# Optimization experiments

Hardware: AMD Instinct MI355X
Metric: run time of the kernel (lower is better)

## Reference

```python
import jax
import jax.numpy as jnp
from jax import lax

D_MODEL = 1024
BATCH = 4
SEQ = 4096
DEPTH = 2

N_EVEN = (DEPTH + 1) // 2
N_ODD = DEPTH // 2
D_FF = 2816
RMS_EPS = 1e-6
MIX_WIDTH = D_MODEL
GMLP_WIDTH = MIX_WIDTH // 2
GMLP_GROUPS = 4
GMLP_GROUP_DIM = GMLP_WIDTH // GMLP_GROUPS
GMLP_CHUNK = 128
MOBA_WIDTH = MIX_WIDTH - GMLP_WIDTH
MOBA_HEAD_DIM = 128
MOBA_HEADS = MOBA_WIDTH // MOBA_HEAD_DIM
MOBA_BLOCK = 256
MOBA_TOPK = 3
MOBA_Q_CHUNK = 64
ROPE_THETA = 500000.0
ROT_DIM = MOBA_HEAD_DIM // 4
HYB_IN_WIDTH = 2 * GMLP_WIDTH + 3 * MOBA_WIDTH
CONV_WIDTH = 3
CONV_DIM = D_MODEL
NEG_INF = -1e30


def rms_norm(x, g):
    xf = x.astype(jnp.float32)
    y = xf * lax.rsqrt(jnp.mean(xf * xf, axis=-1, keepdims=True) + RMS_EPS)
    return (y * g.astype(jnp.float32)).astype(x.dtype)


def swiglu(x, w_gate, w_up, w_down):
    return (jax.nn.silu(x @ w_gate) * (x @ w_up)) @ w_down


def partial_rotary(x, positions):
    half = ROT_DIM // 2
    inv_freq = ROPE_THETA ** (-jnp.arange(half, dtype=jnp.float32) / half)
    ang = positions.astype(jnp.float32)[..., None] * inv_freq
    cos = jnp.cos(ang)[:, :, None, :]
    sin = jnp.sin(ang)[:, :, None, :]
    xf = x.astype(jnp.float32)
    x1, x2, rest = xf[..., :half], xf[..., half:ROT_DIM], xf[..., ROT_DIM:]
    out = jnp.concatenate([x1 * cos - x2 * sin, x2 * cos + x1 * sin, rest], axis=-1)
    return out.astype(x.dtype)


def chunked_gmlp(u, v, v_norm, w_s, b_s):
    bsz, seq, _ = u.shape
    v = rms_norm(v, v_norm)
    v = v.reshape(bsz, seq // GMLP_CHUNK, GMLP_CHUNK, GMLP_GROUPS, GMLP_GROUP_DIM)
    causal = jnp.tril(jnp.ones((GMLP_CHUNK, GMLP_CHUNK), dtype=bool))
    w = jnp.where(causal, w_s, 0)
    mixed = jnp.einsum('gts,bnsgc->bntgc', w, v) + b_s.T[:, :, None]
    return u * mixed.reshape(bsz, seq, GMLP_WIDTH)


def moba_attention(q, k, v):
    bsz, seq, nh, hd = q.shape
    seq_p = -(-seq // MOBA_BLOCK) * MOBA_BLOCK
    pad = ((0, 0), (0, seq_p - seq), (0, 0), (0, 0))
    q, k, v = [jnp.pad(t, pad).transpose(0, 2, 1, 3) for t in (q, k, v)]
    nb = seq_p // MOBA_BLOCK
    k_blk = k.reshape(bsz, nh, nb, MOBA_BLOCK, hd)
    v_blk = v.reshape(bsz, nh, nb, MOBA_BLOCK, hd)
    k_mean = jnp.mean(k_blk.astype(jnp.float32), axis=3)
    n_sel = min(MOBA_TOPK, nb - 1)
    scale = hd ** -0.5
    nq = seq_p // MOBA_Q_CHUNK
    q_chunks = q.reshape(bsz, nh, nq, MOBA_Q_CHUNK, hd).transpose(2, 0, 1, 3, 4)
    gather_blocks = jax.vmap(jax.vmap(lambda blk, ix: blk[ix]))

    def one_chunk(args):
        qc, ci = args
        q0 = ci * MOBA_Q_CHUNK
        qblk = q0 // MOBA_BLOCK
        qpos = q0 + jnp.arange(MOBA_Q_CHUNK)
        qf = qc.astype(jnp.float32)
        k_own = lax.dynamic_index_in_dim(k_blk, qblk, axis=2, keepdims=False).astype(jnp.float32)
        v_own = lax.dynamic_index_in_dim(v_blk, qblk, axis=2, keepdims=False).astype(jnp.float32)
        kpos = qblk * MOBA_BLOCK + jnp.arange(MOBA_BLOCK)
        s_own = jnp.einsum('bhqd,bhkd->bhqk', qf, k_own) * scale
        s_own = jnp.where(kpos[None, :] <= qpos[:, None], s_own, NEG_INF)
        if n_sel > 0:
            gate = jnp.einsum('bhqd,bhnd->bhqn', qf, k_mean)
            gate = jnp.where(jnp.arange(nb) < qblk, gate, NEG_INF)
            _, sel = lax.top_k(gate, n_sel)
            valid = sel < qblk
            k_sel = gather_blocks(k_blk, sel).astype(jnp.float32)
            v_sel = gather_blocks(v_blk, sel).astype(jnp.float32)
            s_sel = jnp.einsum('bhqd,bhqnkd->bhqnk', qf, k_sel) * scale
            s_sel = jnp.where(valid[..., None], s_sel, NEG_INF)
            s_sel = s_sel.reshape(bsz, nh, MOBA_Q_CHUNK, n_sel * MOBA_BLOCK)
            p = jax.nn.softmax(jnp.concatenate([s_sel, s_own], axis=-1), axis=-1)
            p_sel = p[..., :n_sel * MOBA_BLOCK].reshape(bsz, nh, MOBA_Q_CHUNK, n_sel, MOBA_BLOCK)
            p_own = p[..., n_sel * MOBA_BLOCK:]
            out = (jnp.einsum('bhqnk,bhqnkd->bhqd', p_sel, v_sel)
                   + jnp.einsum('bhqk,bhkd->bhqd', p_own, v_own))
        else:
            p_own = jax.nn.softmax(s_own, axis=-1)
            out = jnp.einsum('bhqk,bhkd->bhqd', p_own, v_own)
        return out.astype(qc.dtype)

    out = lax.map(one_chunk, (q_chunks, jnp.arange(nq)))
    out = out.transpose(1, 0, 3, 2, 4).reshape(bsz, seq_p, nh, hd)[:, :seq]
    return out.reshape(bsz, seq, nh * hd)


def hybrid_ab_mixer(h, positions, w_in, v_norm, w_s, b_s, w_out):
    bsz, seq, _ = h.shape
    proj = h @ w_in
    cuts = [GMLP_WIDTH, 2 * GMLP_WIDTH, 2 * GMLP_WIDTH + MOBA_WIDTH, 2 * GMLP_WIDTH + 2 * MOBA_WIDTH]
    u, v_g, q, k, v = jnp.split(proj, cuts, axis=-1)
    a_out = chunked_gmlp(jax.nn.gelu(u), jax.nn.gelu(v_g), v_norm, w_s, b_s)
    heads = (bsz, seq, MOBA_HEADS, MOBA_HEAD_DIM)
    q = partial_rotary(q.reshape(heads), positions)
    k = partial_rotary(k.reshape(heads), positions)
    b_out = moba_attention(q, k, v.reshape(heads))
    return jnp.concatenate([a_out, b_out], axis=-1) @ w_out


def short_conv_mixer(h, w_in, conv_w, w_out):
    proj = h @ w_in
    b_gate, c_gate, xin = jnp.split(proj, 3, axis=-1)
    z = c_gate * xin
    y = lax.conv_general_dilated(z, conv_w[:, None, :], window_strides=(1,),
                                 padding=[(CONV_WIDTH - 1, 0)],
                                 dimension_numbers=('NWC', 'WIO', 'NWC'),
                                 feature_group_count=CONV_DIM)
    return (b_gate * y) @ w_out


def setup_inputs(seed: int = 0) -> dict:
    key = jax.random.key(seed)
    ks = jax.random.split(key, 16)

    def nrm(k, shape, fan_in):
        return jax.random.normal(k, shape, jnp.float32) * (fan_in ** -0.5)

    def gain(k, shape):
        return 1.0 + 0.02 * jax.random.normal(k, shape, jnp.float32)

    return {
        'x': jax.random.normal(ks[0], (BATCH, SEQ, D_MODEL), jnp.float32),
        'positions': jnp.broadcast_to(jnp.arange(SEQ, dtype=jnp.int32)[None, :], (BATCH, SEQ)),
        'ffn_norm': gain(ks[1], (DEPTH, 2, D_MODEL)),
        'ffn_w_gate': nrm(ks[2], (DEPTH, 2, D_MODEL, D_FF), D_MODEL),
        'ffn_w_up': nrm(ks[3], (DEPTH, 2, D_MODEL, D_FF), D_MODEL),
        'ffn_w_down': nrm(ks[4], (DEPTH, 2, D_FF, D_MODEL), D_FF),
        'mix_norm': gain(ks[5], (DEPTH, D_MODEL)),
        'hyb_w_in': nrm(ks[6], (N_EVEN, D_MODEL, HYB_IN_WIDTH), D_MODEL),
        'gmlp_v_norm': gain(ks[7], (N_EVEN, GMLP_WIDTH)),
        'gmlp_w_s': nrm(ks[8], (N_EVEN, GMLP_GROUPS, GMLP_CHUNK, GMLP_CHUNK), GMLP_CHUNK),
        'gmlp_b_s': 1.0 + 0.1 * jax.random.normal(ks[9], (N_EVEN, GMLP_GROUPS, GMLP_CHUNK), jnp.float32),
        'hyb_w_out': nrm(ks[10], (N_EVEN, MIX_WIDTH, D_MODEL), MIX_WIDTH),
        'conv_w_in': nrm(ks[11], (N_ODD, D_MODEL, 3 * CONV_DIM), D_MODEL),
        'conv_w': nrm(ks[12], (N_ODD, CONV_WIDTH, CONV_DIM), CONV_WIDTH),
        'conv_w_out': nrm(ks[13], (N_ODD, CONV_DIM, D_MODEL), CONV_DIM),
        'final_norm': gain(ks[14], (D_MODEL,)),
    }


def reference(x, positions, ffn_norm, ffn_w_gate, ffn_w_up, ffn_w_down, mix_norm,
              hyb_w_in, gmlp_v_norm, gmlp_w_s, gmlp_b_s, hyb_w_out,
              conv_w_in, conv_w, conv_w_out, final_norm):
    for layer in range(DEPTH):
        x = x + 0.5 * swiglu(rms_norm(x, ffn_norm[layer, 0]), ffn_w_gate[layer, 0],
                             ffn_w_up[layer, 0], ffn_w_down[layer, 0])
        h = rms_norm(x, mix_norm[layer])
        i = layer // 2
        if layer % 2 == 0:
            x = x + hybrid_ab_mixer(h, positions, hyb_w_in[i], gmlp_v_norm[i], gmlp_w_s[i],
                                    gmlp_b_s[i], hyb_w_out[i])
        else:
            x = x + short_conv_mixer(h, conv_w_in[i], conv_w[i], conv_w_out[i])
        x = x + 0.5 * swiglu(rms_norm(x, ffn_norm[layer, 1]), ffn_w_gate[layer, 1],
                             ffn_w_up[layer, 1], ffn_w_down[layer, 1])
    return rms_norm(x, final_norm)
```

## Files before the change

kernel.hip:

```cpp
#include <hip/hip_runtime.h>
#include <hip/hip_cooperative_groups.h>
#include <cstdio>
#include <cstdint>
#include <cmath>
namespace cg = cooperative_groups;

namespace pg8 {
#define PG8_LAS __attribute__((address_space(3)))
typedef unsigned short bf16_t;
typedef short bf16x8 __attribute__((ext_vector_type(8)));
typedef float f32x4 __attribute__((ext_vector_type(4)));
typedef unsigned u32x4 __attribute__((ext_vector_type(4)));
constexpr int BM = 256, BK = 64, HALF = 128, HTB = HALF * BK * 2  , STAGE_BYTES = 8 * HTB, NXCD = 8, WGM = 8;

__host__ __device__ __forceinline__ int lds_byte(int r, int c) { const int st = (r >> 4) * 2 + (c >> 5), rr = r & 15, cc = c & 31, ob = rr * 64 + cc * 2; return st * 1024 + (ob ^ (((ob >> 9) & 1) << 5)); }
__host__ __device__ __forceinline__ void stage_rc(int b, int& R, int& C) { const int st = b / 1024, sb = b % 1024, swz = sb ^ (((sb >> 9) & 1) << 5); R = (st >> 1) * 16 + swz / 64; C = (st & 1) * 32 + (swz % 64) / 2; }
__host__ __device__ __forceinline__ int perm32(int rho) { const int n = rho >> 4, i = rho & 15; return 8 * (i >> 2) + 4 * n + (i & 3); }

struct Unit { int pm, pn; };
struct Gemm { const bf16_t* A; const bf16_t* Bt; int M, N, K; };

struct StaticOrder {
    int nM, nN, nwg, G, c;
    __host__ __device__ void init(int M, int N, int G_, int c_) { nM = M / BM; nN = N / BM; nwg = nM * nN; G = G_; c = c_; }
    __host__ __device__ bool next(int i, Unit& u) const {
        const long L = (long)i * G + c; if (L >= nwg) return false;
        int wgid = (int)L; { const int q = nwg / NXCD, r = nwg % NXCD, xcd = wgid % NXCD, off = wgid / NXCD; wgid = (xcd < r ? xcd * (q + 1) : r * (q + 1) + (xcd - r) * q) + off; }
        const int nig = WGM * nN, gid = wgid / nig, fm = gid * WGM, gsz = (nM - fm) < WGM ? (nM - fm) : WGM;
        u.pm = fm + ((wgid % nig) % gsz); u.pn = (wgid % nig) / gsz; return true;
    }
    __device__ __forceinline__ void a_ready(const Unit&) const {}
    __device__ __forceinline__ void done(const Unit&) const {}
};
__device__ __forceinline__ unsigned cvt_pk_bf16(float lo, float hi) { unsigned r; asm volatile("v_cvt_pk_bf16_f32 %0, %1, %2" : "=v"(r) : "v"(lo), "v"(hi)); return r; }
typedef unsigned u32x2 __attribute__((ext_vector_type(2)));
constexpr float RMS_EPS_ = 1e-6f;
__device__ __forceinline__ float ssq_sum16(const float* ssq, int row) { const f32x4* p = (const f32x4*)(ssq + (size_t)row * 16); const f32x4 a = (p[0] + p[1]) + (p[2] + p[3]); return (a[0] + a[1]) + (a[2] + a[3]); }
__device__ __forceinline__ float rstd_row(const float* ssq, int row, float invn) { return __builtin_amdgcn_rsqf(ssq_sum16(ssq, row) * invn + RMS_EPS_); }
__device__ __forceinline__ float sigmoid_fast(float x) { return __builtin_amdgcn_rcpf(1.0f + __builtin_amdgcn_exp2f(-1.4426950408889634f * x)); }
__device__ __forceinline__ float gelu_tanh(float x) { const float y = 0.7978845608028654f * (x + 0.044715f * x * x * x); return x * sigmoid_fast(2.0f * y); }

__device__ __forceinline__ void rstd8(const float* ssq, int row0, int fq, float invn, float (&rs)[2][4]) {
    f32x4 part[2][4];
#pragma unroll
    for (int ai = 0; ai < 2; ++ai)
#pragma unroll
        for (int m = 0; m < 4; ++m) part[ai][m] = *(const f32x4*)(ssq + (size_t)(row0 + ai * HALF + m * 16) * 16 + 4 * fq);
#pragma unroll
    for (int ai = 0; ai < 2; ++ai)
#pragma unroll
        for (int m = 0; m < 4; ++m) { float t = (part[ai][m][0] + part[ai][m][1]) + (part[ai][m][2] + part[ai][m][3]); t += __shfl_xor(t, 16); t += __shfl_xor(t, 32);
            rs[ai][m] = __builtin_amdgcn_rsqf(t * invn + RMS_EPS_); }
}
struct EpiSwiGLU {
    static constexpr bool PERM = true, AFTER_DRAIN = false;
    bf16_t* O; const float* ssq;
    __device__ __forceinline__ void operator()(const f32x4 (&acc)[2][2][4][2], const Unit& u, int wr, int wc, int fr, int fq) const {
        const int row0 = u.pm * BM + wr * 64 + fr, col0 = u.pn * 128 + wc * 32 + 8 * fq;
        float rsv[2][4]; rstd8(ssq, row0, fq, 1.0f / 1024.0f, rsv);
#pragma unroll
        for (int ai = 0; ai < 2; ++ai)
#pragma unroll
            for (int m = 0; m < 4; ++m) { const int row = row0 + ai * HALF + m * 16; const float rs = rsv[ai][m];
                float h[8];
#pragma unroll
                for (int n = 0; n < 2; ++n)
#pragma unroll
                    for (int i = 0; i < 4; ++i) { const float g = acc[ai][0][m][n][i] * rs, up = acc[ai][1][m][n][i] * rs; h[4 * n + i] = g * sigmoid_fast(g) * up; }
                u32x4 w; w.x = cvt_pk_bf16(h[0], h[1]); w.y = cvt_pk_bf16(h[2], h[3]); w.z = cvt_pk_bf16(h[4], h[5]); w.w = cvt_pk_bf16(h[6], h[7]);
                *(u32x4*)(O + (size_t)row * 2816 + col0) = w; }
    }
};
struct EpiResid {
    static constexpr bool PERM = false, AFTER_DRAIN = false;
    bf16_t* XB; float* ssq_out; float scale;
    __device__ __forceinline__ void operator()(const f32x4 (&acc)[2][2][4][2], const Unit& u, int wr, int wc, int fr, int fq) const {
        const int row0 = u.pm * BM + wr * 64 + fr, col0 = u.pn * BM + wc * 32 + 4 * fq;
#pragma unroll
        for (int ai = 0; ai < 2; ++ai) {
            u32x2 b[4][2][2];
#pragma unroll
            for (int m = 0; m < 4; ++m)
#pragma unroll
                for (int bj = 0; bj < 2; ++bj)
#pragma unroll
                    for (int n = 0; n < 2; ++n) b[m][bj][n] = *(const u32x2*)(XB + (size_t)(row0 + ai * HALF + m * 16) * 1024 + col0 + bj * HALF + n * 16);
#pragma unroll
            for (int m = 0; m < 4; ++m) { const int row = row0 + ai * HALF + m * 16; float ss = 0.f;
#pragma unroll
                for (int bj = 0; bj < 2; ++bj)
#pragma unroll
                    for (int n = 0; n < 2; ++n) { const size_t off = (size_t)row * 1024 + col0 + bj * HALF + n * 16; const u32x2 bb = b[m][bj][n];
                        f32x4 v; v[0] = __builtin_bit_cast(float, bb.x << 16); v[1] = __builtin_bit_cast(float, bb.x & 0xffff0000u); v[2] = __builtin_bit_cast(float, bb.y << 16); v[3] = __builtin_bit_cast(float, bb.y & 0xffff0000u);
                        v = v + acc[ai][bj][m][n] * scale;
                        u32x2 w; w.x = cvt_pk_bf16(v[0], v[1]); w.y = cvt_pk_bf16(v[2], v[3]); *(u32x2*)(XB + off) = w;
                        ss += (v[0] * v[0] + v[1] * v[1]) + (v[2] * v[2] + v[3] * v[3]); }
                ss += __shfl_xor(ss, 16); ss += __shfl_xor(ss, 32);
                if (fq == 0) ssq_out[(size_t)row * 16 + u.pn * 4 + wc] = ss; }
            asm volatile("" ::: "memory"); }
    }
};
struct EpiHybIn {
    static constexpr bool PERM = false, AFTER_DRAIN = false;
    bf16_t *U, *VG, *Q, *K, *V; const float* ssq; float* ssqv; float* ksum; const float* rope;
    __device__ __forceinline__ void operator()(const f32x4 (&acc)[2][2][4][2], const Unit& u, int wr, int wc, int fr, int fq) const {
        const int row0 = u.pm * BM + wr * 64 + fr, type = u.pn >> 1, cb = (u.pn & 1) * 256 + wc * 32 + 4 * fq;
        bf16_t* dst = type == 0 ? U : type == 1 ? VG : type == 2 ? Q : type == 3 ? K : V;
        float rsv[2][4]; rstd8(ssq, row0, fq, 1.0f / 1024.0f, rsv);
        f32x4 ks[2][2];
#pragma unroll
        for (int bj = 0; bj < 2; ++bj)
#pragma unroll
            for (int n = 0; n < 2; ++n) ks[bj][n] = (f32x4){0.f, 0.f, 0.f, 0.f};
#pragma unroll
        for (int ai = 0; ai < 2; ++ai)
#pragma unroll
            for (int m = 0; m < 4; ++m) { const int row = row0 + ai * HALF + m * 16; const float rs = rsv[ai][m];
                f32x4 v[2][2];
#pragma unroll
                for (int bj = 0; bj < 2; ++bj)
#pragma unroll
                    for (int n = 0; n < 2; ++n) v[bj][n] = acc[ai][bj][m][n] * rs;
                if (type <= 1) { float ss = 0.f;
#pragma unroll
                    for (int bj = 0; bj < 2; ++bj)
#pragma unroll
                        for (int n = 0; n < 2; ++n)
#pragma unroll
                            for (int i = 0; i < 4; ++i) { const float g = gelu_tanh(v[bj][n][i]); v[bj][n][i] = g; ss += g * g; }
                    if (type == 1) { ss += __shfl_xor(ss, 16); ss += __shfl_xor(ss, 32); if (fq == 0) ssqv[(size_t)row * 8 + (u.pn & 1) * 4 + wc] = ss; } }
                if ((type == 2 || type == 3) && wc == 0) {
                    const f32x4 c4 = *(const f32x4*)(rope + (size_t)row * 32 + 4 * fq), s4 = *(const f32x4*)(rope + (size_t)row * 32 + 16 + 4 * fq);
#pragma unroll
                    for (int bj = 0; bj < 2; ++bj) { const f32x4 x1 = v[bj][0], x2 = v[bj][1]; v[bj][0] = x1 * c4 - x2 * s4; v[bj][1] = x2 * c4 + x1 * s4; } }
                if (type == 3) {
#pragma unroll
                    for (int bj = 0; bj < 2; ++bj)
#pragma unroll
                        for (int n = 0; n < 2; ++n) ks[bj][n] += v[bj][n]; }
#pragma unroll
                for (int bj = 0; bj < 2; ++bj)
#pragma unroll
                    for (int n = 0; n < 2; ++n) { u32x2 w; w.x = cvt_pk_bf16(v[bj][n][0], v[bj][n][1]); w.y = cvt_pk_bf16(v[bj][n][2], v[bj][n][3]);
                        if (type <= 1) *(u32x2*)(dst + (size_t)row * 512 + cb + bj * HALF + n * 16) = w;
                        else *(u32x2*)(dst + ((size_t)((row >> 12) * 4 + (u.pn & 1) * 2 + bj) * 4096 + (row & 4095)) * 128 + wc * 32 + 4 * fq + n * 16) = w;   } }
        if (type == 3) {
#pragma unroll
            for (int bj = 0; bj < 2; ++bj)
#pragma unroll
                for (int n = 0; n < 2; ++n)
#pragma unroll
                    for (int i = 0; i < 4; ++i) { float s = ks[bj][n][i]; s += __shfl_xor(s, 1); s += __shfl_xor(s, 2); s += __shfl_xor(s, 4); s += __shfl_xor(s, 8);
                        if (fr == 0) ksum[(size_t)(u.pm * 2 + wr) * 512 + cb + bj * HALF + n * 16 + i] = s; } }
    }
};
struct EpiConvIn {
    static constexpr bool PERM = true, AFTER_DRAIN = false;
    bf16_t *BG, *Z; const float* ssq;
    __device__ __forceinline__ void operator()(const f32x4 (&acc)[2][2][4][2], const Unit& u, int wr, int wc, int fr, int fq) const {
        const int row0 = u.pm * BM + wr * 64 + fr;
        float rsv[2][4]; rstd8(ssq, row0, fq, 1.0f / 1024.0f, rsv);
#pragma unroll
        for (int ai = 0; ai < 2; ++ai)
#pragma unroll
            for (int m = 0; m < 4; ++m) { const int row = row0 + ai * HALF + m * 16; const float rs = rsv[ai][m];
                if (u.pn < 4) {
#pragma unroll
                    for (int bj = 0; bj < 2; ++bj) { const f32x4 a = acc[ai][bj][m][0] * rs, b = acc[ai][bj][m][1] * rs;
                        u32x4 w; w.x = cvt_pk_bf16(a[0], a[1]); w.y = cvt_pk_bf16(a[2], a[3]); w.z = cvt_pk_bf16(b[0], b[1]); w.w = cvt_pk_bf16(b[2], b[3]);
                        *(u32x4*)(BG + (size_t)row * 1024 + u.pn * 256 + bj * HALF + wc * 32 + 8 * fq) = w; }
                } else { const float r2 = rs * rs; const f32x4 a = acc[ai][0][m][0] * acc[ai][1][m][0] * r2, b = acc[ai][0][m][1] * acc[ai][1][m][1] * r2;
                    u32x4 w; w.x = cvt_pk_bf16(a[0], a[1]); w.y = cvt_pk_bf16(a[2], a[3]); w.z = cvt_pk_bf16(b[0], b[1]); w.w = cvt_pk_bf16(b[2], b[3]);
                    *(u32x4*)(Z + (size_t)row * 1024 + (u.pn - 4) * 128 + wc * 32 + 8 * fq) = w; } }
    }
};
template <class Epi, class Sched, bool ALIGN_EPI = false, bool SP2 = false>
__device__ __forceinline__ void gemm_phase(PG8_LAS unsigned char* lds, const Gemm g, const Sched& S, const Epi& E, const int wave_s) {
    unsigned ones_o = ~0u; asm volatile("" : "+s"(ones_o)); const int tid_o = (int)__builtin_amdgcn_mbcnt_hi(ones_o, __builtin_amdgcn_mbcnt_lo(ones_o, 0u)) | (wave_s << 6);
    const int tid = tid_o, wid = __builtin_amdgcn_readfirstlane(tid >> 6), lane = tid & 63, wr = wid >> 2, wc = wid & 3, fr = lane & 15, fq = lane >> 4;
    const int K = g.K, nt = K / BK;
    unsigned voffA[2], voffB[2];
#pragma unroll
    for (int i = 0; i < 2; ++i) { int R, C; stage_rc(tid * 16 + i * 8192, R, C); const int Rb = Epi::PERM ? ((R & ~31) + perm32(R & 31)) : R;
        voffA[i] = (unsigned)(R * K + C) * 2u; voffB[i] = (unsigned)(Rb * K + C) * 2u; }
    const size_t kstep = (size_t)(BK * 2);
    const size_t hstep = (size_t)HALF * K * 2;
    const size_t tstep = 2 * hstep;
    const unsigned ldsw = (unsigned)wid * 1024u;
    const int aoff = lds_byte(wr * 64 + fr, fq * 8), boff = lds_byte(wc * 32 + fr, fq * 8);
#define PG8_SA(b, h) (((b) * 2 + (h)) * HTB)
#define PG8_SB(b, h) ((4 + (b) * 2 + (h)) * HTB)
#define PG8_STAGE(bufoff, gbase, voff) do { _Pragma("unroll") for (int _i = 0; _i < 2; ++_i) \
        __builtin_amdgcn_global_load_lds((const unsigned*)((const char*)(gbase) + (voff)[_i]), (PG8_LAS unsigned*)(lds + (bufoff) + ldsw + _i * 8192), 16, 0, 0); } while (0)
#define PG8_LDA(dst, b, h) do { _Pragma("unroll") for (int m = 0; m < 4; ++m) _Pragma("unroll") for (int k = 0; k < 2; ++k) dst[m][k] = *(const PG8_LAS bf16x8*)(lds + PG8_SA(b, h) + aoff + m * 2048 + k * 1024); } while (0)
// ... 39 lines not shown
            const char* a1 = cA + (size_t)(t + 1) * kstep;
            const char* a2 = last ? nA : cA + (size_t)(t + 2) * kstep; const char* b2 = last ? nB : cB + (size_t)(t + 2) * kstep;
            const char* a3 = a2 + kstep; const char* b3 = b2 + kstep;
            if (last && has_next) S.a_ready(nxt);
            if constexpr (SP2) {
            PG8_LDB(B0, 0, 0); PG8_LDB(B1, 0, 1); PG8_SCHED; PG8_LDA(At, 0, 0); PG8_STAGE(PG8_SA(1, 1), a1 + hstep, voffA);
            PG8_WAIT_V(8); PG8_WAIT_L(0); PG8_BAR; PG8_MMA(0, 0, At, B0); PG8_MMA(0, 1, At, B1); PG8_BAR; PG8_SCHED;
            PG8_LDA(At, 0, 1); PG8_STAGE(PG8_SB(0, 0), b2, voffB); PG8_STAGE(PG8_SB(0, 1), b2 + hstep, voffB); PG8_STAGE(PG8_SA(0, 0), a2, voffA);
            PG8_WAIT_V(8); PG8_WAIT_L(0); PG8_BAR; PG8_MMA(1, 0, At, B0); PG8_MMA(1, 1, At, B1); PG8_BAR; PG8_SCHED;
            PG8_LDB(B0, 1, 0); PG8_LDB(B1, 1, 1); PG8_SCHED; PG8_LDA(At, 1, 0); PG8_STAGE(PG8_SA(0, 1), a2 + hstep, voffA);
            PG8_WAIT_V(8); PG8_WAIT_L(0); PG8_BAR; PG8_MMA(0, 0, At, B0); PG8_MMA(0, 1, At, B1); PG8_BAR; PG8_SCHED;
            PG8_LDA(At, 1, 1); PG8_STAGE(PG8_SB(1, 0), b3, voffB); PG8_STAGE(PG8_SB(1, 1), b3 + hstep, voffB); PG8_STAGE(PG8_SA(1, 0), a3, voffA);
            PG8_WAIT_V(8); PG8_WAIT_L(0); PG8_BAR; PG8_MMA(1, 0, At, B0); PG8_MMA(1, 1, At, B1); PG8_BAR; PG8_SCHED;
            } else {
            PG8_LDB(B0, 0, 0); PG8_SCHED; PG8_LDA(At, 0, 0); PG8_STAGE(PG8_SA(1, 1), a1 + hstep, voffA);
            PG8_WAIT_L(8); PG8_BAR; PG8_WAIT_L(0); PG8_MMA(0, 0, At, B0); PG8_BAR; PG8_SCHED;
            PG8_LDB(B1, 0, 1); PG8_STAGE(PG8_SB(0, 0), b2, voffB);
            PG8_BAR; PG8_WAIT_L(0); PG8_MMA(0, 1, At, B1); PG8_BAR;
            PG8_LDA(At, 0, 1); PG8_STAGE(PG8_SA(0, 0), a2, voffA);
            PG8_BAR; PG8_WAIT_L(0); PG8_MMA(1, 0, At, B0); PG8_BAR; PG8_SCHED;
            PG8_STAGE(PG8_SB(0, 1), b2 + hstep, voffB);
            PG8_WAIT_V(6); PG8_BAR; PG8_MMA(1, 1, At, B1); PG8_BAR;
            PG8_LDB(B0, 1, 0); PG8_SCHED; PG8_LDA(At, 1, 0); PG8_STAGE(PG8_SA(0, 1), a2 + hstep, voffA);
            PG8_WAIT_L(8); PG8_BAR; PG8_WAIT_L(0); PG8_MMA(0, 0, At, B0); PG8_BAR; PG8_SCHED;
            PG8_LDB(B1, 1, 1); PG8_STAGE(PG8_SB(1, 0), b3, voffB);
            PG8_BAR; PG8_WAIT_L(0); PG8_MMA(0, 1, At, B1); PG8_BAR;
            PG8_LDA(At, 1, 1); PG8_STAGE(PG8_SA(1, 0), a3, voffA);
            PG8_BAR; PG8_WAIT_L(0); PG8_MMA(1, 0, At, B0); PG8_BAR; PG8_SCHED;
            PG8_STAGE(PG8_SB(1, 1), b3 + hstep, voffB);
            PG8_WAIT_V(6); PG8_BAR; PG8_MMA(1, 1, At, B1); PG8_BAR;
            }
        }
        if constexpr (ALIGN_EPI) { if (wr == 0) PG8_BAR; }
        if constexpr (!Epi::AFTER_DRAIN) { E(acc, cur, wr, wc, fr, fq); S.done(cur); }
        if (!has_next) break;
#pragma unroll
        for (int a = 0; a < 2; ++a)
#pragma unroll
            for (int b = 0; b < 2; ++b)
#pragma unroll
                for (int m = 0; m < 4; ++m)
#pragma unroll
                    for (int n = 0; n < 2; ++n) acc[a][b][m][n] = (f32x4){0.f, 0.f, 0.f, 0.f};
        cur = nxt; cA = nA; cB = nB; ++ui;
        if constexpr (ALIGN_EPI) { if (wr == 1) PG8_BAR; }
    }
    PG8_WAIT_V(0);
    if constexpr (!ALIGN_EPI) { if (wr == 0) PG8_BAR; }
    PG8_BAR;
    if constexpr (Epi::AFTER_DRAIN) { E.fused(acc, cur, wr, wc, fr, fq, lds, wid, lane); S.done(cur); }
#undef PG8_SA
#undef PG8_SB
#undef PG8_STAGE
#undef PG8_LDA
#undef PG8_LDB
#undef PG8_MMA
#undef PG8_WAIT_V
#undef PG8_WAIT_L
#undef PG8_BAR
#undef PG8_SCHED
}
}
#define LAS __attribute__((address_space(3)))
typedef unsigned short bf16;
typedef float f32x4 __attribute__((ext_vector_type(4)));
typedef float f32x16 __attribute__((ext_vector_type(16)));
typedef short bf16x8 __attribute__((ext_vector_type(8)));
// ... 139 lines not shown
    __builtin_amdgcn_sched_barrier(0);
#pragma unroll
    for (int it = 0; it < 4; ++it) { const int s = srow + 32 * it; const f32x4 sva = sv0[it] + sv1[it];
        const float rs = __builtin_amdgcn_rsqf(((sva[0] + sva[1]) + (sva[2] + sva[3])) * (1.0f / 512.0f) + 1e-6f);
        const unsigned xs[4] = {x[it].x, x[it].y, x[it].z, x[it].w};
#pragma unroll
        for (int e = 0; e < 4; ++e) { const float a = bf_lo(xs[e]) * rs * (e < 2 ? g0[2 * e] : g1[2 * e - 4]), b = bf_hi(xs[e]) * rs * (e < 2 ? g0[2 * e + 1] : g1[2 * e - 3]);
            const unsigned pk = pk2(a, b);
            Vt[(ch * 8 + 2 * e) * 136 + s] = (bf16)(pk & 0xffffu); Vt[(ch * 8 + 2 * e + 1) * 136 + s] = (bf16)(pk >> 16); } }
    __syncthreads();
    pg8::f32x4 acc[8];
#pragma unroll
    for (int c = 0; c < 8; ++c) acc[c] = (pg8::f32x4){0.f, 0.f, 0.f, 0.f};
#pragma unroll
    for (int st = 0; st < 4; ++st) if (st < nsteps) {
        const int s0 = 32 * st + 8 * fq;
        float wv[8] = {wa[st][0], wa[st][1], wa[st][2], wa[st][3], wb[st][0], wb[st][1], wb[st][2], wb[st][3]};
#pragma unroll
        for (int e = 0; e < 8; ++e) wv[e] = (s0 + e <= t) ? wv[e] : 0.f;
        u32x4 wpk; wpk.x = pk2(wv[0], wv[1]); wpk.y = pk2(wv[2], wv[3]); wpk.z = pk2(wv[4], wv[5]); wpk.w = pk2(wv[6], wv[7]);
        const bf16x8 wf = __builtin_bit_cast(bf16x8, wpk);
#pragma unroll
        for (int c = 0; c < 8; ++c) { const bf16x8 vf = *(const LAS bf16x8*)(Vt + (16 * c + fr) * 136 + 32 * st + 8 * fq);
            acc[c] = __builtin_amdgcn_mfma_f32_16x16x32_bf16(vf, wf, acc[c], 0, 0, 0); }
    }
#pragma unroll
    for (int c = 0; c < 8; ++c) {
        const float o0 = bf_lo(uu[c].x) * (acc[c][0] + bias), o1 = bf_hi(uu[c].x) * (acc[c][1] + bias), o2 = bf_lo(uu[c].y) * (acc[c][2] + bias), o3 = bf_hi(uu[c].y) * (acc[c][3] + bias);
        u32x2 o; o.x = pk2(o0, o1); o.y = pk2(o2, o3);
        *(u32x2*)(AB + tok * 1024 + g * 128 + 16 * c + 4 * fq) = o; }
    __syncthreads();
}

constexpr int AT_KP = 272, AT_VP = 320;
constexpr int AT_KB = 0, AT_VB = 2 * 64 * AT_KP, AT_MASK = AT_VB + 2 * 64 * AT_VP, AT_KM = AT_MASK + 512, AT_TILES = AT_KM + 8192, AT_MISC = AT_TILES + 320;
constexpr int AT_MO = 0, AT_ML = 65536;
__device__ __forceinline__ int crow16(int i, int h) { return (i & 3) + 8 * (i >> 2) + 4 * h; }
__device__ __forceinline__ bf16x8 pack8(float a0, float a1, float a2, float a3, float a4, float a5, float a6, float a7) {
    u32x4 p; p.x = pk2(a0, a1); p.y = pk2(a2, a3); p.z = pk2(a4, a5); p.w = pk2(a6, a7); return __builtin_bit_cast(bf16x8, p); }
__device__ __forceinline__ s16x4 tr_read(const LAS unsigned char* p) { return __builtin_bit_cast(s16x4, __builtin_amdgcn_ds_read_tr16_b64_v4i16((LAS v4i16_t*)p)); }

__device__ __forceinline__ void attn_unit(LAS unsigned char* lds, const bf16* Q, const bf16* K, const bf16* V, const float* ksum, bf16* AB, int b, int h, int j, int tid_in) {
    int tid = tid_in; asm volatile("" : "+v"(tid));
    const int lane = tid & 63, wave = tid >> 6, wq = wave & 3, kh = wave >> 2, r = lane & 31, hh = lane >> 5;
    const int qblk = j >> 1, q0 = 128 * j;
    const size_t tokbase = (size_t)b * SEQ_;
    const size_t hbase = (size_t)(b * 4 + h) * SEQ_;
    LAS float* km = (LAS float*)(lds + AT_KM);
    LAS unsigned* MASK = (LAS unsigned*)(lds + AT_MASK);
    LAS int* TILES = (LAS int*)(lds + AT_TILES);
    LAS unsigned* MISC = (LAS unsigned*)(lds + AT_MISC);
    for (int i = tid; i < qblk * 128; i += NTHR) km[i] = (ksum[(size_t)((b * 16 + (i >> 7)) * 2) * 512 + h * 128 + (i & 127)] + ksum[(size_t)((b * 16 + (i >> 7)) * 2 + 1) * 512 + h * 128 + (i & 127)]) * (1.0f / 256.0f);
    __syncthreads();
    {
        const int qi = tid >> 2, qt = tid & 3;
        const bf16* qp = Q + (hbase + q0 + qi) * 128 + qt * 32;
        float qv[32];
#pragma unroll
        for (int c = 0; c < 4; ++c) { const u32x4 x = *(const u32x4*)(qp + 8 * c);
            qv[8 * c + 0] = bf_lo(x.x); qv[8 * c + 1] = bf_hi(x.x); qv[8 * c + 2] = bf_lo(x.y); qv[8 * c + 3] = bf_hi(x.y);
            qv[8 * c + 4] = bf_lo(x.z); qv[8 * c + 5] = bf_hi(x.z); qv[8 * c + 6] = bf_lo(x.w); qv[8 * c + 7] = bf_hi(x.w); }
        float b0 = -3e38f, b1 = -3e38f, b2 = -3e38f; int i0 = -1, i1 = -1, i2 = -1;
        for (int n = 0; n < qblk; ++n) { const LAS float* kp = km + n * 128 + qt * 32; float s = 0.f;
#pragma unroll
            for (int d = 0; d < 32; ++d) s += qv[d] * kp[d];
            s += __shfl_xor(s, 1); s += __shfl_xor(s, 2);
// ... 19 lines not shown
#pragma unroll
      for (int st = 0; st < 8; ++st) qf[st] = *(const bf16x8*)(qp + st * 16); }
    const int skey0 = tid >> 4, sch = tid & 15;
    const unsigned loff = (unsigned)(tid * 16);
    const char* Kg = (const char*)(K + hbase * 128);
    const char* Vg = (const char*)(V + hbase * 128);
    u32x4 kr0, kr1, vr0, vr1;
#define AT_LOADK(key0) do { const char* tb_ = Kg + (size_t)(key0) * 256; kr0 = *(const u32x4*)(tb_ + loff); kr1 = *(const u32x4*)(tb_ + 8192 + loff); } while (0)
#define AT_LOADV(key0) do { const char* tb_ = Vg + (size_t)(key0) * 256; vr0 = *(const u32x4*)(tb_ + loff); vr1 = *(const u32x4*)(tb_ + 8192 + loff); } while (0)
#define AT_STOREK(buf) do { *(LAS u32x4*)(lds + AT_KB + (buf) * 64 * AT_KP + skey0 * AT_KP + sch * 16) = kr0; *(LAS u32x4*)(lds + AT_KB + (buf) * 64 * AT_KP + (skey0 + 32) * AT_KP + sch * 16) = kr1; } while (0)
#define AT_STOREV(buf) do { *(LAS u32x4*)(lds + AT_VB + (buf) * 64 * AT_VP + skey0 * AT_VP + sch * 16) = vr0; *(LAS u32x4*)(lds + AT_VB + (buf) * 64 * AT_VP + (skey0 + 32) * AT_VP + sch * 16) = vr1; } while (0)
    AT_LOADK(__builtin_amdgcn_readfirstlane(TILES[0])); AT_LOADV(__builtin_amdgcn_readfirstlane(TILES[0])); AT_STOREK(0); AT_STOREV(0);
    __syncthreads();
    f32x16 O[4];
#pragma unroll
    for (int g = 0; g < 4; ++g)
#pragma unroll
        for (int i = 0; i < 16; ++i) O[g][i] = 0.f;
    float mrun = -1e30f, lrun = 0.f;
    const float sc = 0.08838834764831845f * 1.4426950408889634f;
    const int g1 = (lane >> 4) & 1, q_ = (lane & 15) >> 2, p_ = lane & 3;
    const int koff = (32 * kh + r) * AT_KP + hh * 16;
    const int voff = (32 * kh + 4 * hh + q_) * AT_VP + (16 * g1 + 4 * p_) * 2;
    for (int it = 0; it < nt; ++it) {
        const int key0 = __builtin_amdgcn_readfirstlane(TILES[it]);
        const bool more = it + 1 < nt;
        if (more) { const int kn = __builtin_amdgcn_readfirstlane(TILES[it + 1]); AT_LOADK(kn); AT_LOADV(kn); }
        const LAS unsigned char* Kb = lds + AT_KB + (it & 1) * 64 * AT_KP + koff;
        const LAS unsigned char* Vb = lds + AT_VB + (it & 1) * 64 * AT_VP + voff;
        bf16x8 kfr[8];
#pragma unroll
        for (int st = 0; st < 8; ++st) kfr[st] = *(const LAS bf16x8*)(Kb + st * 32);
        __builtin_amdgcn_sched_barrier(0);
        f32x16 p;
#pragma unroll
        for (int i = 0; i < 16; ++i) p[i] = 0.f;
#pragma unroll
        for (int st = 0; st < 8; ++st) p = __builtin_amdgcn_mfma_f32_32x32x16_bf16(kfr[st], qf[st], p, 0, 0, 0);
        s16x4 vlo[4], vhi[4];
#pragma unroll
        for (int g = 0; g < 4; ++g) { vlo[g] = tr_read(Vb + g * 64); vhi[g] = tr_read(Vb + g * 64 + 8 * AT_VP); }
        __builtin_amdgcn_sched_barrier(0);
        const int n = key0 >> 8; const bool own = (n == qblk);
        float ls = 0.f;
        if (own) {
#pragma unroll
            for (int i = 0; i < 16; ++i) { const int key = key0 + 32 * kh + crow16(i, hh); p[i] = (key <= qpos) ? p[i] : -__builtin_inff(); } }
        const float bias = (own || ((mymask >> n) & 1u)) ? 0.f : -__builtin_inff();
        {
            float mxr = fmaxf(fmaxf(p[0], p[1]), fmaxf(p[2], p[3]));
#pragma unroll
            for (int i = 4; i < 16; i += 4) mxr = fmaxf(mxr, fmaxf(fmaxf(p[i], p[i + 1]), fmaxf(p[i + 2], p[i + 3])));
            float mx = mxr * sc + bias; mx = fmaxf(mx, __shfl_xor(mx, 32));
            if (__any(mx > mrun + 8.0f)) { const float mnew = fmaxf(mrun, mx), alpha = __builtin_amdgcn_exp2f(mrun - mnew); mrun = mnew; lrun *= alpha;
#pragma unroll
                for (int g = 0; g < 4; ++g)
#pragma unroll
                    for (int i = 0; i < 16; ++i) O[g][i] *= alpha; }
            const float nb = bias - mrun;
#pragma unroll
            for (int i = 0; i < 16; ++i) { p[i] = __builtin_amdgcn_exp2f(__builtin_fmaf(p[i], sc, nb)); ls += p[i]; }
        }
        lrun += ls;
        const bf16x8 pb0 = pack8(p[0], p[1], p[2], p[3], p[4], p[5], p[6], p[7]), pb1 = pack8(p[8], p[9], p[10], p[11], p[12], p[13], p[14], p[15]);
        __builtin_amdgcn_sched_barrier(0);
        s16x4 wlo[4], whi[4];
#pragma unroll
        for (int g = 0; g < 4; ++g) { wlo[g] = tr_read(Vb + 16 * AT_VP + g * 64); whi[g] = tr_read(Vb + 16 * AT_VP + g * 64 + 8 * AT_VP); }
        __builtin_amdgcn_sched_barrier(0);
#pragma unroll
        for (int g = 0; g < 4; ++g) { const bf16x8 vf = {vlo[g][0], vlo[g][1], vlo[g][2], vlo[g][3], vhi[g][0], vhi[g][1], vhi[g][2], vhi[g][3]};
// ... 33 lines not shown
                u32x2 w; w.x = pk2(o[0], o[1]); w.y = pk2(o[2], o[3]);
                *(u32x2*)(op + 32 * g + 8 * jj + 4 * hh) = w; }
    }
    __syncthreads();
}
constexpr int CV_GU = 16 * 176, CV_DN = 44 * 32, CV_FFN = CV_GU + CV_DN, CV_HI = 16 * 80, CV_HO = 16 * 32, CV_CI = 16 * 96, CV_CO = 16 * 32, CV_ALL = 4 * CV_FFN + CV_HI + CV_HO + CV_CI + CV_CO;
typedef const __attribute__((address_space(4))) Args* KArgP;
__device__ __forceinline__ void convert_items(KArgP ka, unsigned char* ws, int lo, int hi, int first, int stride, int lane) {
#define IN_(i) (ka->in[i])
#define WSP(T, off) ((T*)(ws + (off)))
    for (int it = lo + first; it < hi; it += stride) {
        int r = it;
        if (r < 4 * CV_FFN) { const int f = r / CV_FFN; r -= f * CV_FFN;
            bf16* GU = WSP(bf16, WS_WFFN + f * WFFN_STRIDE); bf16* DN = WSP(bf16, WS_WFFN + f * WFFN_STRIDE + WFFN_DN);
            if (r < CV_GU) { const int kb = r / 176, nb = r % 176, n0 = 32 * nb, tile = n0 >> 8, rr = n0 & 255;
                const float* src = (rr < 128 ? IN_(3) : IN_(4)) + (size_t)f * D_ * FF_; const int c0 = tile * 128 + (rr & 127);
                transpose_item(src, FF_, D_, c0, GU, n0, IN_(2) + f * D_, kb, lane);
            } else { r -= CV_GU; const int kb = r / 32, nb = r % 32;
                transpose_item(IN_(5) + (size_t)f * FF_ * D_, D_, FF_, 32 * nb, DN, 32 * nb, nullptr, kb, lane); }
            continue; }
        r -= 4 * CV_FFN;
        if (r < CV_HI) { const int kb = r / 80, nb = r % 80; transpose_item(IN_(7), 2560, D_, 32 * nb, WSP(bf16, WS_HYBIN), 32 * nb, IN_(6), kb, lane); continue; } r -= CV_HI;
        if (r < CV_HO) { const int kb = r / 32, nb = r % 32; transpose_item(IN_(11), D_, D_, 32 * nb, WSP(bf16, WS_HYBOUT), 32 * nb, nullptr, kb, lane); continue; } r -= CV_HO;
        if (r < CV_CI) { const int kb = r / 96, nb = r % 96, n0 = 32 * nb; int c0 = n0;
            if (n0 >= 1024) { const int t = (n0 - 1024) >> 8, rr = (n0 - 1024) & 255; c0 = (rr < 128 ? 1024 : 2048) + 128 * t + (rr & 127); }
            transpose_item(IN_(12), 3072, D_, c0, WSP(bf16, WS_CONVIN), n0, IN_(6) + D_, kb, lane); continue; } r -= CV_CI;
        { const int kb = r / 32, nb = r % 32; transpose_item(IN_(14), D_, D_, 32 * nb, WSP(bf16, WS_CONVOUT), 32 * nb, nullptr, kb, lane); }
    }
#undef IN_
#undef WSP
}
#define CONVERT_ON_IDLE(nunits, lo, hi) do { const int rem_ = (nunits) % G; if (bx >= rem_) { KA_FRESH(); LANE_FRESH(); convert_items(ka, ws, (lo), (hi), (bx - rem_) * NWAVES + wave, (G - rem_) * NWAVES, lane); } } while (0)

#ifndef PROBE_SYNC
#define PROBE_SYNC 0
#endif
#ifndef PROBE_P0
#define PROBE_P0 0
#endif
#ifndef PROBE_G1
#define PROBE_G1 0
#endif
#ifndef PROBE_ATT
#define PROBE_ATT 0
#endif
#ifndef PROBE_MIX
#define PROBE_MIX 0
#endif
#define GSYNC() do { KA_FRESH(); XcdBarrier xb_; xb_.bar = (unsigned*)(ws + WS_BAR); xb_.x = xb_xcc_id(); xb_.st = (volatile LAS unsigned*)(lds + LDS_CTL_OFF) + 8; xcd_barrier(xb_); if (PROBE_SYNC) xcd_barrier(xb_); } while (0)
__global__ void __launch_bounds__(NTHR, 2) fwd_megakernel(Args a) {
    extern __shared__ __attribute__((aligned(16))) unsigned char lds_raw[];
    cg::grid_group grid = cg::this_grid();
    LAS unsigned char* lds = (LAS unsigned char*)lds_raw;
    const int wave = __builtin_amdgcn_readfirstlane((int)threadIdx.x >> 6);
#define LANE_FRESH() unsigned ones_ = ~0u; asm volatile("" : "+s"(ones_)); const int lane = (int)__builtin_amdgcn_mbcnt_hi(ones_, __builtin_amdgcn_mbcnt_lo(ones_, 0u)); const int tid = (wave << 6) | lane; (void)tid
    const int G = gridDim.x, bx = blockIdx.x;
    const int vcu = (G % 8 == 0) ? (bx % 8) * (G / 8) + bx / 8 : bx;
    const int gw = vcu * NWAVES + wave, NGW = G * NWAVES, NGT = G * NTHR;
#define KA_FRESH() KArgP ka = (KArgP)__builtin_amdgcn_kernarg_segment_ptr(); asm volatile("" : "+s"(ka)); unsigned char* const ws = ka->ws; (void)ws
#define IN_(i) (ka->in[i])
#define WSP(T, off) ((T*)(ws + (off)))
    {
        KA_FRESH();
        if (ws == nullptr) grid.sync();
    }
    { LANE_FRESH(); if (tid < 64) ((LAS unsigned*)(lds + LDS_CTL_OFF))[tid] = 0u; }
    __syncthreads();
    { KA_FRESH(); (void)xcd_barrier_post((unsigned*)(ws + WS_BAR), (volatile LAS unsigned*)(lds + LDS_CTL_OFF) + 8); }

#pragma unroll 1
    for (int rep = 0; rep < 1 + PROBE_P0; ++rep) {
        KA_FRESH(); LANE_FRESH(); const int gt = bx * NTHR + tid;
        float* ssq = WSP(float, WS_SSQ); float* rope = WSP(float, WS_ROPE); bf16* XB = WSP(bf16, WS_XB);
        const float* x_in = IN_(0); const int* pos = (const int*)IN_(1);
        for (int i = gt; i < M_ * 16; i += NGT) { const int tok = i >> 4, f = i & 15;
            const float ang = (float)pos[tok] * ka->inv_freq[f];
            double t = (double)ang * 0.15915494309189535; t -= __builtin_rint(t); const float fr = (float)t;
            rope[(size_t)tok * 32 + f] = __builtin_amdgcn_cosf(fr); rope[(size_t)tok * 32 + 16 + f] = __builtin_amdgcn_sinf(fr); }
        for (int m = gw; m < M_; m += NGW) { const f32x4* xr = (const f32x4*)(x_in + (size_t)m * D_) + lane; f32x4 v[4]; float s = 0.f;
#pragma unroll
            for (int j = 0; j < 4; ++j) v[j] = __builtin_nontemporal_load(xr + 64 * j);
            __builtin_amdgcn_sched_barrier(0);
#pragma unroll
            for (int j = 0; j < 4; ++j) s += (v[j][0] * v[j][0] + v[j][1] * v[j][1]) + (v[j][2] * v[j][2] + v[j][3] * v[j][3]);
            s = wave_sum(s); if (lane < 4) ((f32x4*)(ssq + (size_t)m * 16))[lane] = (f32x4){lane == 0 ? s : 0.f, 0.f, 0.f, 0.f};
            u32x2* o8 = (u32x2*)(XB + (size_t)m * D_) + lane;
#pragma unroll
            for (int j = 0; j < 4; ++j) { u32x2 w; w.x = pk2(v[j][0], v[j][1]); w.y = pk2(v[j][2], v[j][3]); o8[64 * j] = w; } }
        convert_items(ka, ws, 0, CV_FFN, gw, NGW, lane);
    }
    GSYNC();

#pragma unroll 1
    for (int f = 0; f < 4; ++f) {
        const int ri = (f == 0) ? 0 : (f == 1) ? 2 : (f == 2) ? 3 : 5, wi = (f == 0) ? 1 : (f == 1) ? 3 : (f == 2) ? 4 : 6;
#pragma unroll 1
        for (int rep = 0; rep < 1 + PROBE_G1; ++rep) {
            KA_FRESH();
            pg8::Gemm g{WSP(bf16, WS_XB), WSP(bf16, WS_WFFN + f * WFFN_STRIDE), M_, 2 * FF_, D_}; pg8::StaticOrder S; S.init(M_, 2 * FF_, G, bx);
            pg8::EpiSwiGLU E{WSP(bf16, WS_ACT), WSP(float, WS_SSQ) + (size_t)ri * M_ * 16};
            pg8::gemm_phase<pg8::EpiSwiGLU, pg8::StaticOrder, true, true>(lds, g, S, E, wave);
        }
        if (f < 3) CONVERT_ON_IDLE(64 * 22, (f + 1) * CV_FFN, (f + 2) * CV_FFN);
        if (f == 0) CONVERT_ON_IDLE(64 * 22, 4 * CV_FFN, 4 * CV_FFN + CV_HI + CV_HO);
        GSYNC();
        {
            KA_FRESH();
            pg8::Gemm g{WSP(bf16, WS_ACT), WSP(bf16, WS_WFFN + f * WFFN_STRIDE + WFFN_DN), M_, D_, FF_}; pg8::StaticOrder S; S.init(M_, D_, G, bx);
            pg8::EpiResid E{WSP(bf16, WS_XB), WSP(float, WS_SSQ) + (size_t)wi * M_ * 16, 0.5f};
            pg8::gemm_phase<pg8::EpiResid, pg8::StaticOrder, true, true>(lds, g, S, E, wave);
        }
        GSYNC();
        if (f == 0) {
            {
                KA_FRESH();
                pg8::Gemm g{WSP(bf16, WS_XB), WSP(bf16, WS_HYBIN), M_, 2560, D_}; pg8::StaticOrder S; S.init(M_, 2560, G, bx);
                pg8::EpiHybIn E{WSP(bf16, WS_U), WSP(bf16, WS_VG), WSP(bf16, WS_Q), WSP(bf16, WS_K), WSP(bf16, WS_V), WSP(float, WS_SSQ) + (size_t)1 * M_ * 16, WSP(float, WS_SSQV), WSP(float, WS_KSUM), WSP(float, WS_ROPE)};
                pg8::gemm_phase<pg8::EpiHybIn, pg8::StaticOrder, true, true>(lds, g, S, E, wave);
            }
            CONVERT_ON_IDLE(64 * 10, 4 * CV_FFN + CV_HI + CV_HO, CV_ALL);
            GSYNC();
#pragma unroll 1
            for (int rep = 0; rep < 1 + PROBE_MIX; ++rep) { KA_FRESH(); LANE_FRESH(); const int tq = tid;
                for (int e = bx; e < 512; e += G) gmlp_unit(lds, WSP(bf16, WS_VG), WSP(bf16, WS_U), WSP(float, WS_SSQV), IN_(8), IN_(9), IN_(10), WSP(bf16, WS_AB), e >> 2, e & 3, tq);
                for (int e0 = bx; e0 < 256; e0 += G) {
                    const int xcd = (G == 256) ? (e0 & 7) : (e0 >> 5), c = (G == 256) ? (e0 >> 3) : (e0 & 31);
#pragma unroll 1
                    for (int ar = 0; ar < 2 * (1 + PROBE_ATT); ++ar) { const int bh = 2 * xcd + (ar & 1);
                        attn_unit(lds, WSP(bf16, WS_Q), WSP(bf16, WS_K), WSP(bf16, WS_V), WSP(float, WS_KSUM), WSP(bf16, WS_AB), bh >> 2, bh & 3, (ar & 1) ? 31 - c : c, tq); } } }
            GSYNC();
            {
                KA_FRESH();
                pg8::Gemm g{WSP(bf16, WS_AB), WSP(bf16, WS_HYBOUT), M_, D_, D_}; pg8::StaticOrder S; S.init(M_, D_, G, bx);
                pg8::EpiResid E{WSP(bf16, WS_XB), WSP(float, WS_SSQ) + (size_t)2 * M_ * 16, 1.0f};
                pg8::gemm_phase<pg8::EpiResid, pg8::StaticOrder, true, true>(lds, g, S, E, wave);
            }
            GSYNC();
        }
        if (f == 2) {
            {
                KA_FRESH();
                pg8::Gemm g{WSP(bf16, WS_XB), WSP(bf16, WS_CONVIN), M_, 3072, D_}; pg8::StaticOrder S; S.init(M_, 3072, G, bx);
                pg8::EpiConvIn E{WSP(bf16, WS_BG), WSP(bf16, WS_Z), WSP(float, WS_SSQ) + (size_t)4 * M_ * 16};
                pg8::gemm_phase<pg8::EpiConvIn, pg8::StaticOrder, true, true>(lds, g, S, E, wave);
            }
            GSYNC();
            {
                KA_FRESH();
                const bf16* Zb = WSP(bf16, WS_Z); const bf16* BGb = WSP(bf16, WS_BG); bf16* CMb = WSP(bf16, WS_CM); const float* conv_w = IN_(13);
                LANE_FRESH(); const int gt2 = bx * NTHR + tid;
                for (int i = gt2; i < M_ * 128; i += NGT) { const int tok = i >> 7, ch = i & 127, s = tok & (SEQ_ - 1);
                    const u32x4 z0 = *(const u32x4*)(Zb + (size_t)tok * 1024 + ch * 8);
                    u32x4 z1 = (u32x4){0u, 0u, 0u, 0u}, z2 = (u32x4){0u, 0u, 0u, 0u};
                    if (s >= 1) z1 = *(const u32x4*)(Zb + (size_t)(tok - 1) * 1024 + ch * 8);
                    if (s >= 2) z2 = *(const u32x4*)(Zb + (size_t)(tok - 2) * 1024 + ch * 8);
                    const u32x4 bg = *(const u32x4*)(BGb + (size_t)tok * 1024 + ch * 8);
                    __builtin_amdgcn_sched_barrier(0);
                    const unsigned a0[4] = {z0.x, z0.y, z0.z, z0.w}, a1[4] = {z1.x, z1.y, z1.z, z1.w}, a2[4] = {z2.x, z2.y, z2.z, z2.w}, ab[4] = {bg.x, bg.y, bg.z, bg.w};
                    unsigned o[4];
#pragma unroll
                    for (int e = 0; e < 4; ++e) { const int c = ch * 8 + 2 * e;
                        const float lo = bf_lo(ab[e]) * (conv_w[c] * bf_lo(a2[e]) + conv_w[1024 + c] * bf_lo(a1[e]) + conv_w[2048 + c] * bf_lo(a0[e]));
                        const float hi = bf_hi(ab[e]) * (conv_w[c + 1] * bf_hi(a2[e]) + conv_w[1024 + c + 1] * bf_hi(a1[e]) + conv_w[2048 + c + 1] * bf_hi(a0[e]));
                        o[e] = pk2(lo, hi); }
                    *(u32x4*)(CMb + (size_t)tok * 1024 + ch * 8) = (u32x4){o[0], o[1], o[2], o[3]}; }
            }
            GSYNC();
            {
                KA_FRESH();
                pg8::Gemm g{WSP(bf16, WS_CM), WSP(bf16, WS_CONVOUT), M_, D_, D_}; pg8::StaticOrder S; S.init(M_, D_, G, bx);
                pg8::EpiResid E{WSP(bf16, WS_XB), WSP(float, WS_SSQ) + (size_t)5 * M_ * 16, 1.0f};
                pg8::gemm_phase<pg8::EpiResid, pg8::StaticOrder, true, true>(lds, g, S, E, wave);
            }
            GSYNC();
        }
    }
// ... 36 lines not shown
```

Measured before the change: 1.459 ms.

## Precompute per-row RMS rstd into an LDS table before GEMM phases; split QK MFMA chain

Before each normalized GEMM phase (SwiGLU, HybIn, ConvIn), every workgroup fills an LDS table of per-row rstd values for all units it will process. The epilogues then read this table instead of reloading the 16-partial sum-of-squares from global memory and reducing with shuffles per tile. The attention QK product is also split into two independent MFMA accumulator chains that are summed at the end, to shorten the dependency chain. The changes add a __syncthreads and an LDS region per phase, and assume a workgroup handles at most 14 units.

```diff
diff --git a/kernel.hip b/kernel.hip
--- a/kernel.hip
+++ b/kernel.hip
@@ -52,12 +52,20 @@
         for (int m = 0; m < 4; ++m) { float t = (part[ai][m][0] + part[ai][m][1]) + (part[ai][m][2] + part[ai][m][3]); t += __shfl_xor(t, 16); t += __shfl_xor(t, 32);
             rs[ai][m] = __builtin_amdgcn_rsqf(t * invn + RMS_EPS_); }
 }
+constexpr int RS_TABLE_OFF = 131072 + 1024, RS_TABLE_UNITS = 14;
+__device__ __forceinline__ void rs8_lds(PG8_LAS unsigned char* lds, int ui, int wr, int fr, float (&rs)[2][4]) {
+    const PG8_LAS float* t = (const PG8_LAS float*)(lds + RS_TABLE_OFF) + ui * 256 + wr * 64 + fr;
+#pragma unroll
+    for (int ai = 0; ai < 2; ++ai)
+#pragma unroll
+        for (int m = 0; m < 4; ++m) rs[ai][m] = t[ai * HALF + m * 16];
+}
 struct EpiSwiGLU {
     static constexpr bool PERM = true, AFTER_DRAIN = false;
-    bf16_t* O; const float* ssq;
-    __device__ __forceinline__ void operator()(const f32x4 (&acc)[2][2][4][2], const Unit& u, int wr, int wc, int fr, int fq) const {
+    bf16_t* O; PG8_LAS unsigned char* lds;
+    __device__ __forceinline__ void operator()(const f32x4 (&acc)[2][2][4][2], const Unit& u, int wr, int wc, int fr, int fq, int ui) const {
         const int row0 = u.pm * BM + wr * 64 + fr, col0 = u.pn * 128 + wc * 32 + 8 * fq;
-        float rsv[2][4]; rstd8(ssq, row0, fq, 1.0f / 1024.0f, rsv);
+        float rsv[2][4]; rs8_lds(lds, ui, wr, fr, rsv);
 #pragma unroll
         for (int ai = 0; ai < 2; ++ai)
 #pragma unroll
@@ -74,7 +82,7 @@
 struct EpiResid {
     static constexpr bool PERM = false, AFTER_DRAIN = false;
     bf16_t* XB; float* ssq_out; float scale;
-    __device__ __forceinline__ void operator()(const f32x4 (&acc)[2][2][4][2], const Unit& u, int wr, int wc, int fr, int fq) const {
+    __device__ __forceinline__ void operator()(const f32x4 (&acc)[2][2][4][2], const Unit& u, int wr, int wc, int fr, int fq, int ui) const {
         const int row0 = u.pm * BM + wr * 64 + fr, col0 = u.pn * BM + wc * 32 + 4 * fq;
 #pragma unroll
         for (int ai = 0; ai < 2; ++ai) {
@@ -102,11 +110,11 @@
 };
 struct EpiHybIn {
     static constexpr bool PERM = false, AFTER_DRAIN = false;
-    bf16_t *U, *VG, *Q, *K, *V; const float* ssq; float* ssqv; float* ksum; const float* rope;
-    __device__ __forceinline__ void operator()(const f32x4 (&acc)[2][2][4][2], const Unit& u, int wr, int wc, int fr, int fq) const {
+    bf16_t *U, *VG, *Q, *K, *V; PG8_LAS unsigned char* lds; float* ssqv; float* ksum; const float* rope;
+    __device__ __forceinline__ void operator()(const f32x4 (&acc)[2][2][4][2], const Unit& u, int wr, int wc, int fr, int fq, int ui) const {
         const int row0 = u.pm * BM + wr * 64 + fr, type = u.pn >> 1, cb = (u.pn & 1) * 256 + wc * 32 + 4 * fq;
         bf16_t* dst = type == 0 ? U : type == 1 ? VG : type == 2 ? Q : type == 3 ? K : V;
-        float rsv[2][4]; rstd8(ssq, row0, fq, 1.0f / 1024.0f, rsv);
+        float rsv[2][4]; rs8_lds(lds, ui, wr, fr, rsv);
         f32x4 ks[2][2];
 #pragma unroll
         for (int bj = 0; bj < 2; ++bj)
@@ -156,10 +164,10 @@
 };
 struct EpiConvIn {
     static constexpr bool PERM = true, AFTER_DRAIN = false;
-    bf16_t *BG, *Z; const float* ssq;
-    __device__ __forceinline__ void operator()(const f32x4 (&acc)[2][2][4][2], const Unit& u, int wr, int wc, int fr, int fq) const {
+    bf16_t *BG, *Z; PG8_LAS unsigned char* lds;
+    __device__ __forceinline__ void operator()(const f32x4 (&acc)[2][2][4][2], const Unit& u, int wr, int wc, int fr, int fq, int ui) const {
         const int row0 = u.pm * BM + wr * 64 + fr;
-        float rsv[2][4]; rstd8(ssq, row0, fq, 1.0f / 1024.0f, rsv);
+        float rsv[2][4]; rs8_lds(lds, ui, wr, fr, rsv);
 #pragma unroll
         for (int ai = 0; ai < 2; ++ai)
 #pragma unroll
@@ -265,7 +273,7 @@
             }
         }
         if constexpr (ALIGN_EPI) { if (wr == 0) PG8_BAR; }
-        if constexpr (!Epi::AFTER_DRAIN) { E(acc, cur, wr, wc, fr, fq); S.done(cur); }
+        if constexpr (!Epi::AFTER_DRAIN) { E(acc, cur, wr, wc, fr, fq, ui); S.done(cur); }
         if (!has_next) break;
 #pragma unroll
         for (int a = 0; a < 2; ++a)
@@ -471,6 +479,9 @@
     __syncthreads();
 }
 
+#ifndef PROBE_QK
+#define PROBE_QK 0
+#endif
 constexpr int AT_KP = 272, AT_VP = 320;
 constexpr int AT_KB = 0, AT_VB = 2 * 64 * AT_KP, AT_MASK = AT_VB + 2 * 64 * AT_VP, AT_KM = AT_MASK + 512, AT_TILES = AT_KM + 8192, AT_MISC = AT_TILES + 320;
 constexpr int AT_MO = 0, AT_ML = 65536;
@@ -556,11 +567,16 @@
 #pragma unroll
         for (int st = 0; st < 8; ++st) kfr[st] = *(const LAS bf16x8*)(Kb + st * 32);
         __builtin_amdgcn_sched_barrier(0);
-        f32x16 p;
-#pragma unroll
-        for (int i = 0; i < 16; ++i) p[i] = 0.f;
-#pragma unroll
-        for (int st = 0; st < 8; ++st) p = __builtin_amdgcn_mfma_f32_32x32x16_bf16(kfr[st], qf[st], p, 0, 0, 0);
+        f32x16 p, pe;
+#pragma unroll
+        for (int i = 0; i < 16; ++i) { p[i] = 0.f; pe[i] = 0.f; }
+#pragma unroll
+        for (int st = 0; st < 4; ++st) { p = __builtin_amdgcn_mfma_f32_32x32x16_bf16(kfr[2 * st], qf[2 * st], p, 0, 0, 0); pe = __builtin_amdgcn_mfma_f32_32x32x16_bf16(kfr[2 * st + 1], qf[2 * st + 1], pe, 0, 0, 0); }
+#pragma unroll
+        for (int i = 0; i < 16; ++i) p[i] += pe[i];
+#if PROBE_QK
+        { f32x16 pz = p; _Pragma("unroll") for (int st = 0; st < 8; ++st) pz = __builtin_amdgcn_mfma_f32_32x32x16_bf16(kfr[st], qf[st], pz, 0, 0, 0); _Pragma("unroll") for (int i = 0; i < 16; ++i) p[i] = (pz[i] > 3e38f) ? pz[i] : p[i]; }
+#endif
         s16x4 vlo[4], vhi[4];
 #pragma unroll
         for (int g = 0; g < 4; ++g) { vlo[g] = tr_read(Vb + g * 64); vhi[g] = tr_read(Vb + g * 64 + 8 * AT_VP); }
@@ -660,6 +676,9 @@
 }
 #define CONVERT_ON_IDLE(nunits, lo, hi) do { const int rem_ = (nunits) % G; if (bx >= rem_) { KA_FRESH(); LANE_FRESH(); convert_items(ka, ws, (lo), (hi), (bx - rem_) * NWAVES + wave, (G - rem_) * NWAVES, lane); } } while (0)
 
+#define RS_TABLE_FILL(S_, ssq_) do { LANE_FRESH(); PG8_LAS float* rt_ = (PG8_LAS float*)(lds + pg8::RS_TABLE_OFF); \
+        for (int ix_ = tid; ix_ < pg8::RS_TABLE_UNITS * 256; ix_ += NTHR) { pg8::Unit u_; if ((S_).next(ix_ >> 8, u_)) rt_[ix_] = pg8::rstd_row((ssq_), u_.pm * 256 + (ix_ & 255), 1.0f / 1024.0f); } \
+        __syncthreads(); } while (0)
 #ifndef PROBE_SYNC
 #define PROBE_SYNC 0
 #endif
@@ -726,7 +745,8 @@
         for (int rep = 0; rep < 1 + PROBE_G1; ++rep) {
             KA_FRESH();
             pg8::Gemm g{WSP(bf16, WS_XB), WSP(bf16, WS_WFFN + f * WFFN_STRIDE), M_, 2 * FF_, D_}; pg8::StaticOrder S; S.init(M_, 2 * FF_, G, bx);
-            pg8::EpiSwiGLU E{WSP(bf16, WS_ACT), WSP(float, WS_SSQ) + (size_t)ri * M_ * 16};
+            RS_TABLE_FILL(S, WSP(float, WS_SSQ) + (size_t)ri * M_ * 16);
+            pg8::EpiSwiGLU E{WSP(bf16, WS_ACT), lds};
             pg8::gemm_phase<pg8::EpiSwiGLU, pg8::StaticOrder, true, true>(lds, g, S, E, wave);
         }
         if (f < 3) CONVERT_ON_IDLE(64 * 22, (f + 1) * CV_FFN, (f + 2) * CV_FFN);
@@ -743,7 +763,8 @@
             {
                 KA_FRESH();
                 pg8::Gemm g{WSP(bf16, WS_XB), WSP(bf16, WS_HYBIN), M_, 2560, D_}; pg8::StaticOrder S; S.init(M_, 2560, G, bx);
-                pg8::EpiHybIn E{WSP(bf16, WS_U), WSP(bf16, WS_VG), WSP(bf16, WS_Q), WSP(bf16, WS_K), WSP(bf16, WS_V), WSP(float, WS_SSQ) + (size_t)1 * M_ * 16, WSP(float, WS_SSQV), WSP(float, WS_KSUM), WSP(float, WS_ROPE)};
+                RS_TABLE_FILL(S, WSP(float, WS_SSQ) + (size_t)1 * M_ * 16);
+                pg8::EpiHybIn E{WSP(bf16, WS_U), WSP(bf16, WS_VG), WSP(bf16, WS_Q), WSP(bf16, WS_K), WSP(bf16, WS_V), lds, WSP(float, WS_SSQV), WSP(float, WS_KSUM), WSP(float, WS_ROPE)};
                 pg8::gemm_phase<pg8::EpiHybIn, pg8::StaticOrder, true, true>(lds, g, S, E, wave);
             }
             CONVERT_ON_IDLE(64 * 10, 4 * CV_FFN + CV_HI + CV_HO, CV_ALL);
@@ -769,7 +790,8 @@
             {
                 KA_FRESH();
                 pg8::Gemm g{WSP(bf16, WS_XB), WSP(bf16, WS_CONVIN), M_, 3072, D_}; pg8::StaticOrder S; S.init(M_, 3072, G, bx);
-                pg8::EpiConvIn E{WSP(bf16, WS_BG), WSP(bf16, WS_Z), WSP(float, WS_SSQ) + (size_t)4 * M_ * 16};
+                RS_TABLE_FILL(S, WSP(float, WS_SSQ) + (size_t)4 * M_ * 16);
+                pg8::EpiConvIn E{WSP(bf16, WS_BG), WSP(bf16, WS_Z), lds};
                 pg8::gemm_phase<pg8::EpiConvIn, pg8::StaticOrder, true, true>(lds, g, S, E, wave);
             }
             GSYNC();
```

Result: no change. 1.435 ms (-1.6%).
